# Performance work log

Hardware: AMD Instinct MI355X
Metric: run time of the kernel (lower is better)

The kernel has to match this reference:

```python
import math
import jax, jax.numpy as jnp
from jax import lax

D_MODEL = 1024
BATCH = 8
SEQ = 8192
DEPTH = 2
DEC_BATCH = 32
DEC_SEQ = 16
PAST_LEN = 2048

CHUNK = 64
Q_BLOCK = 128
DA_HEADS = 8
DA_HEAD_DIM = 64
DA_K_ROW = 2 * DA_HEAD_DIM
DA_V_DIM = 2 * DA_HEAD_DIM
ROPE_DIM = DA_HEAD_DIM // 4
ROPE_THETA = 500000.0
GLA_HEADS = 4
GLA_DK = D_MODEL // 2 // GLA_HEADS
GLA_DV = D_MODEL // GLA_HEADS
GLA_RANK = 16
GLA_GATE_NORM = 16.0
D_FF = 2816
CONV_W = 3
EPS = 1e-6
DA_QK = DA_HEADS * 2 * DA_HEAD_DIM
DA_V = DA_HEADS * DA_V_DIM
GLA_QK = GLA_HEADS * GLA_DK
GLA_V = GLA_HEADS * GLA_DV
D_IN = 2 * DA_QK + DA_V + 2 * GLA_QK + 2 * GLA_V + GLA_RANK + 2 * D_MODEL


def _rmsnorm(x, w):
    xf = x.astype(jnp.float32)
    y = xf * lax.rsqrt(jnp.mean(xf * xf, axis=-1, keepdims=True) + EPS)
    return (y * w.astype(jnp.float32)).astype(x.dtype)


def _rope(x, pos):
    half = ROPE_DIM // 2
    inv = ROPE_THETA ** (-jnp.arange(half, dtype=jnp.float32) * 2.0 / ROPE_DIM)
    ang = pos.astype(jnp.float32)[:, None] * inv[None, :]
    cos = jnp.cos(ang)[None, :, None, None, :].astype(x.dtype)
    sin = jnp.sin(ang)[None, :, None, None, :].astype(x.dtype)
    x1 = x[..., :half]
    x2 = x[..., half:ROPE_DIM]
    return jnp.concatenate([x1 * cos - x2 * sin, x2 * cos + x1 * sin, x[..., ROPE_DIM:]], axis=-1)


def _diff_weights(s, lam):
    p = jax.nn.softmax(s, axis=-1)
    return p[:, :, 0] - lam * p[:, :, 1]


def _diff_attn_prompt(q, k, v, lam):
    B, S = q.shape[0], q.shape[1]
    nb = S // Q_BLOCK
    qb = jnp.moveaxis(q.reshape(B, nb, Q_BLOCK, DA_HEADS, 2, DA_HEAD_DIM), 1, 0)
    kpos = jnp.arange(S)
    vf = v.astype(jnp.float32)
    scale = DA_HEAD_DIM ** -0.5

    def block(args):
        qi, bi = args
        s = jnp.einsum('bqhcd,bkhcd->bhcqk', qi, k).astype(jnp.float32) * scale
        qpos = bi * Q_BLOCK + jnp.arange(Q_BLOCK)
        limit = (qpos // CHUNK + 1) * CHUNK
        mask = kpos[None, :] < limit[:, None]
        s = jnp.where(mask, s, -jnp.inf)
        w = _diff_weights(s, lam)
        return jnp.einsum('bhqk,bkhd->bqhd', w, vf)

    o = lax.map(block, (qb, jnp.arange(nb)))
    return jnp.moveaxis(o, 0, 1).reshape(B, S, DA_HEADS, DA_V_DIM)


def _diff_attn_sample(q, k_all, v_all, lam):
    s = jnp.einsum('bqhcd,bkhcd->bhcqk', q, k_all).astype(jnp.float32) * (DA_HEAD_DIM ** -0.5)
    w = _diff_weights(s, lam)
    return jnp.einsum('bhqk,bkhd->bqhd', w, v_all.astype(jnp.float32))


def _gla_chunk(S, inp):
    q, k, v, g = inp
    C = q.shape[2]
    b = jnp.cumsum(g, axis=2)
    o_inter = jnp.einsum('bhtk,bhkv->bhtv', q * jnp.exp(b), S)
    causal = jnp.tril(jnp.ones((C, C), dtype=bool))
    rel = b[:, :, :, None, :] - b[:, :, None, :, :]
    decay = jnp.exp(jnp.where(causal[:, :, None], rel, -jnp.inf))
    A = jnp.sum(q[:, :, :, None, :] * k[:, :, None, :, :] * decay, axis=-1)
    o = o_inter + jnp.einsum('bhts,bhsv->bhtv', A, v)
    b_last = b[:, :, -1:, :]
    S_new = (jnp.exp(b_last[:, :, 0, :])[..., None] * S
             + jnp.einsum('bhsk,bhsv->bhkv', k * jnp.exp(b_last - b), v))
    return S_new, o


def _gla(q, k, v, g, S0):
    B, H, L = q.shape[0], q.shape[1], q.shape[2]
    C = CHUNK if L % CHUNK == 0 else L
    n = L // C

    def split(t):
        return jnp.moveaxis(t.reshape(B, H, n, C, t.shape[-1]), 2, 0)

    S, o = lax.scan(_gla_chunk, S0, (split(q), split(k), split(v), split(g)))
    o = jnp.moveaxis(o, 0, 2).reshape(B, H, L, GLA_DV)
    return o, S


def _layer(x, pos, kv_past, S0, conv_past, li, w_in, w_gk2, b_gk2, lq1, lk1, lq2, lk2,
           da_norm_w, gla_norm_w, w_o, pre_mix_w, post_mix_w, pre_ffn_w, post_ffn_w,
           w_up, conv_w, conv_b, w_down):
    B, L = x.shape[0], x.shape[1]
    f32 = jnp.float32
    xn = _rmsnorm(x, pre_mix_w)
    proj = xn @ w_in
    sizes = (DA_QK, DA_QK, DA_V, GLA_QK, GLA_QK, GLA_V, GLA_V, GLA_RANK, D_MODEL)
    cuts = []
    acc = 0
    for sz in sizes:
        acc += sz
        cuts.append(acc)
    qa, ka, va, qg, kg, vg, rg, lr, ga, gb = jnp.split(proj, cuts, axis=-1)

    qa = _rope(qa.reshape(B, L, DA_HEADS, 2, DA_HEAD_DIM), pos)
    ka = _rope(ka.reshape(B, L, DA_HEADS, 2, DA_HEAD_DIM), pos)
    va = va.reshape(B, L, DA_HEADS, DA_V_DIM)
    lam_init = 0.8 - 0.6 * math.exp(-0.3 * li)
    lam = (jnp.exp(jnp.sum(lq1.astype(f32) * lk1.astype(f32)))
           - jnp.exp(jnp.sum(lq2.astype(f32) * lk2.astype(f32))) + lam_init)
    if kv_past is None:
        oa = _diff_attn_prompt(qa, ka, va, lam)
    else:
        k_past, v_past = kv_past
        P = k_past.shape[1]
        k_all = jnp.concatenate(
            [k_past.reshape(B, P, DA_HEADS, 2, DA_HEAD_DIM).astype(ka.dtype), ka], axis=1)
        v_all = jnp.concatenate([v_past.astype(va.dtype), va], axis=1)
        oa = _diff_attn_sample(qa, k_all, v_all, lam)
    oa = (_rmsnorm(oa, da_norm_w) * (1.0 - lam_init)).reshape(B, L, D_MODEL).astype(x.dtype)
    new_k = ka.reshape(B, L, DA_HEADS, DA_K_ROW)
    new_v = va

    def heads(t, d):
        return t.reshape(B, L, GLA_HEADS, d).transpose(0, 2, 1, 3).astype(f32)

    gk = jax.nn.log_sigmoid((lr @ w_gk2 + b_gk2).astype(f32)) / GLA_GATE_NORM
    og, S_new = _gla(heads(qg, GLA_DK) * (GLA_DK ** -0.5), heads(kg, GLA_DK),
                     heads(vg, GLA_DV), heads(gk, GLA_DK), S0.astype(f32))
    og = og.transpose(0, 2, 1, 3)
    og = _rmsnorm(og, gla_norm_w) * jax.nn.silu(rg.astype(f32)).reshape(B, L, GLA_HEADS, GLA_DV)
    ob = og.reshape(B, L, D_MODEL).astype(x.dtype)

    merged = jax.nn.sigmoid(ga) * oa + jax.nn.sigmoid(gb) * ob
    h = x + _rmsnorm(merged @ w_o, post_mix_w)

    hn = _rmsnorm(h, pre_ffn_w)
    u, g = jnp.split(hn @ w_up, [D_FF], axis=-1)
    gpad = jnp.concatenate([conv_past.astype(g.dtype), g], axis=1)
    gc = conv_b + sum(conv_w[j] * gpad[:, j:j + L] for j in range(CONV_W))
    ffn = (jax.nn.gelu(gc, approximate=True) * u) @ w_down
    out = h + _rmsnorm(ffn, post_ffn_w)
    return out, new_k, new_v, S_new, gpad[:, -(CONV_W - 1):]


def setup_inputs(seed: int = 0) -> dict:
    key = jax.random.key(seed)
    ks = jax.random.split(key, 32)
    nrm = jax.random.normal
    f32 = jnp.float32
    return {
        "x_prompt": nrm(ks[0], (BATCH, SEQ, D_MODEL), f32),
        "x_sample": nrm(ks[1], (DEC_BATCH, DEC_SEQ, D_MODEL), f32),
        "cache_k": nrm(ks[2], (DEPTH, DEC_BATCH, PAST_LEN, DA_HEADS, DA_K_ROW), f32),
        "cache_v": nrm(ks[3], (DEPTH, DEC_BATCH, PAST_LEN, DA_HEADS, DA_V_DIM), f32),
        "state_gla": nrm(ks[4], (DEPTH, DEC_BATCH, GLA_HEADS, GLA_DK, GLA_DV), f32),
        "state_conv": nrm(ks[5], (DEPTH, DEC_BATCH, CONV_W - 1, D_FF), f32),
        "w_in": nrm(ks[6], (DEPTH, D_MODEL, D_IN), f32) * D_MODEL ** -0.5,
        "w_gk2": nrm(ks[7], (DEPTH, GLA_RANK, GLA_QK), f32) * GLA_RANK ** -0.5,
        "b_gk2": nrm(ks[8], (DEPTH, GLA_QK), f32) * 0.1,
        "lambda_q1": nrm(ks[9], (DEPTH, DA_HEAD_DIM), f32) * 0.1,
        "lambda_k1": nrm(ks[10], (DEPTH, DA_HEAD_DIM), f32) * 0.1,
        "lambda_q2": nrm(ks[11], (DEPTH, DA_HEAD_DIM), f32) * 0.1,
        "lambda_k2": nrm(ks[12], (DEPTH, DA_HEAD_DIM), f32) * 0.1,
        "da_norm_w": 1.0 + 0.05 * nrm(ks[13], (DEPTH, DA_V_DIM), f32),
        "gla_norm_w": 1.0 + 0.05 * nrm(ks[14], (DEPTH, GLA_DV), f32),
        "w_o": nrm(ks[15], (DEPTH, D_MODEL, D_MODEL), f32) * D_MODEL ** -0.5,
        "pre_mix_w": 1.0 + 0.05 * nrm(ks[16], (DEPTH, D_MODEL), f32),
        "post_mix_w": 1.0 + 0.05 * nrm(ks[17], (DEPTH, D_MODEL), f32),
        "pre_ffn_w": 1.0 + 0.05 * nrm(ks[18], (DEPTH, D_MODEL), f32),
        "post_ffn_w": 1.0 + 0.05 * nrm(ks[19], (DEPTH, D_MODEL), f32),
        "w_up": nrm(ks[20], (DEPTH, D_MODEL, 2 * D_FF), f32) * D_MODEL ** -0.5,
        "conv_w": nrm(ks[21], (DEPTH, CONV_W, D_FF), f32) * CONV_W ** -0.5,
        "conv_b": nrm(ks[22], (DEPTH, D_FF), f32) * 0.02,
        "w_down": nrm(ks[23], (DEPTH, D_FF, D_MODEL), f32) * D_FF ** -0.5,
    }


def reference(x_prompt, x_sample, cache_k, cache_v, state_gla, state_conv,
              w_in, w_gk2, b_gk2, lambda_q1, lambda_k1, lambda_q2, lambda_k2,
              da_norm_w, gla_norm_w, w_o, pre_mix_w, post_mix_w, pre_ffn_w, post_ffn_w,
              w_up, conv_w, conv_b, w_down):
    B, S = x_prompt.shape[0], x_prompt.shape[1]
    L = x_sample.shape[1]
    P = cache_k.shape[2]
    pos_p = jnp.arange(S)
    pos_s = P + jnp.arange(L)
    hp, hs = x_prompt, x_sample
    kp_l, vp_l, sp_l, cp_l = [], [], [], []
    ks_l, vs_l, ss_l, cs_l = [], [], [], []
    for li in range(DEPTH):
        params = (w_in[li], w_gk2[li], b_gk2[li], lambda_q1[li], lambda_k1[li],
                  lambda_q2[li], lambda_k2[li], da_norm_w[li], gla_norm_w[li], w_o[li],
                  pre_mix_w[li], post_mix_w[li], pre_ffn_w[li], post_ffn_w[li],
                  w_up[li], conv_w[li], conv_b[li], w_down[li])
        S0_p = jnp.zeros((B, GLA_HEADS, GLA_DK, GLA_DV), jnp.float32)
        conv0_p = jnp.zeros((B, CONV_W - 1, D_FF), x_prompt.dtype)
        hp, kp, vp, sp, cp = _layer(hp, pos_p, None, S0_p, conv0_p, li, *params)
        hs, kn, vn, sn, cn = _layer(hs, pos_s, (cache_k[li], cache_v[li]),
                                    state_gla[li], state_conv[li], li, *params)
        kp_l.append(kp); vp_l.append(vp); sp_l.append(sp); cp_l.append(cp)
        ks_l.append(kn); vs_l.append(vn); ss_l.append(sn.astype(state_gla.dtype)); cs_l.append(cn)
    return (hp, hs,
            jnp.stack(kp_l), jnp.stack(vp_l), jnp.stack(sp_l), jnp.stack(cp_l),
            jnp.stack(ks_l), jnp.stack(vs_l), jnp.stack(ss_l), jnp.stack(cs_l))
```

## Files before the change

### kernel.hip

```cpp
#include <hip/hip_runtime.h>
#include <cstdio>
#include <cstdint>
#include <cmath>
__device__ __forceinline__ int opaque_tid() { int t = threadIdx.x; asm volatile("" : "+v"(t)); return t; }
namespace pg8 {
#define PG8_LAS __attribute__((address_space(3)))
typedef unsigned short bf16_t;
typedef short bf16x8 __attribute__((ext_vector_type(8)));
typedef float f32x4 __attribute__((ext_vector_type(4)));
typedef unsigned u32x4 __attribute__((ext_vector_type(4)));
constexpr int BM = 256, BK = 64, HALF = 128, HTB = HALF * BK * 2  , STAGE_BYTES = 8 * HTB, NXCD = 8, WGM = 8;

__host__ __device__ __forceinline__ int lds_byte(int r, int c) { const int st = (r >> 4) * 2 + (c >> 5), rr = r & 15, cc = c & 31, ob = rr * 64 + cc * 2; return st * 1024 + (ob ^ (((ob >> 9) & 1) << 5)); }
__host__ __device__ __forceinline__ void stage_rc(int b, int& R, int& C) { const int st = b / 1024, sb = b % 1024, swz = sb ^ (((sb >> 9) & 1) << 5); R = (st >> 1) * 16 + swz / 64; C = (st & 1) * 32 + (swz % 64) / 2; }
__host__ __device__ __forceinline__ int perm32(int rho) { const int n = rho >> 4, i = rho & 15; return 8 * (i >> 2) + 4 * n + (i & 3); }

struct Unit { int pm, pn, ko; };
struct Gemm { const __attribute__((address_space(1))) bf16_t* A; const __attribute__((address_space(1))) bf16_t* Bt; int M, N, K, ld; };

struct StaticOrder {
    int nM, nN, nwg, G, c;
    __host__ __device__ void init(int M, int N, int G_, int c_) { nM = M / BM; nN = N / BM; nwg = nM * nN; G = G_; c = c_; }
    __host__ __device__ bool next(int i, Unit& u) const {
        const long L = (long)i * G + c; if (L >= nwg) return false;
        int wgid = (int)L; { const int q = nwg / NXCD, r = nwg % NXCD, xcd = wgid % NXCD, off = wgid / NXCD; wgid = (xcd < r ? xcd * (q + 1) : r * (q + 1) + (xcd - r) * q) + off; }
        const int nig = WGM * nN, gid = wgid / nig, fm = gid * WGM, gsz = (nM - fm) < WGM ? (nM - fm) : WGM;
        u.pm = fm + ((wgid % nig) % gsz); u.pn = (wgid % nig) / gsz; u.ko = 0; return true;
    }
    __device__ __forceinline__ void a_ready(const Unit&) const {}
    __device__ __forceinline__ void done(const Unit&) const {}
};

__device__ __forceinline__ unsigned cvt_pk_bf16(float lo, float hi) { unsigned r; asm volatile("v_cvt_pk_bf16_f32 %0, %1, %2" : "=v"(r) : "v"(lo), "v"(hi)); return r; }
template <class Epi, class Sched, bool ALIGN_EPI = false, bool SP2 = false>
__device__ __forceinline__ void gemm_phase(PG8_LAS unsigned char* lds, const Gemm g, const Sched& S, const Epi& E) {
    const int tid = opaque_tid(), wid = __builtin_amdgcn_readfirstlane(tid >> 6), lane = tid & 63, wr = wid >> 2, wc = wid & 3, fr = lane & 15, fq = lane >> 4;
    const int K = g.ld, nt = g.K / BK;
    unsigned voffA[2], voffB[2];
#pragma unroll
    for (int i = 0; i < 2; ++i) { int R, C; stage_rc(tid * 16 + i * 8192, R, C); const int Rb = Epi::PERM ? ((R & ~31) + perm32(R & 31)) : R;
        voffA[i] = (unsigned)(R * K + C) * 2u; voffB[i] = (unsigned)(Rb * K + C) * 2u; }
    const size_t kstep = (size_t)(BK * 2);
    const size_t hstep = (size_t)HALF * K * 2;
    const size_t tstep = 2 * hstep;
    const unsigned ldsw = (unsigned)wid * 1024u;
    const int aoff = lds_byte(wr * 64 + fr, fq * 8), boff = lds_byte(wc * 32 + fr, fq * 8);
#define PG8_SA(b, h) (((b) * 2 + (h)) * HTB)
#define PG8_SB(b, h) ((4 + (b) * 2 + (h)) * HTB)
#define PG8_STAGE(bufoff, gbase, voff) do { _Pragma("unroll") for (int _i = 0; _i < 2; ++_i) \
        __builtin_amdgcn_global_load_lds((const unsigned*)((const char*)(gbase) + (voff)[_i]), (PG8_LAS unsigned*)(lds + (bufoff) + ldsw + _i * 8192), 16, 0, 0); } while (0)
#define PG8_LDA(dst, b, h) do { _Pragma("unroll") for (int m = 0; m < 4; ++m) _Pragma("unroll") for (int k = 0; k < 2; ++k) dst[m][k] = *(const PG8_LAS bf16x8*)(lds + PG8_SA(b, h) + aoff + m * 2048 + k * 1024); } while (0)
#define PG8_LDB(dst, b, h) do { _Pragma("unroll") for (int n = 0; n < 2; ++n) _Pragma("unroll") for (int k = 0; k < 2; ++k) dst[n][k] = *(const PG8_LAS bf16x8*)(lds + PG8_SB(b, h) + boff + n * 2048 + k * 1024); } while (0)
#define PG8_MMA(ai, bj, At, Bt) do { __builtin_amdgcn_s_setprio(1); _Pragma("unroll") for (int m = 0; m < 4; ++m) _Pragma("unroll") for (int n = 0; n < 2; ++n) _Pragma("unroll") for (int k = 0; k < 2; ++k) \
        acc[ai][bj][m][n] = __builtin_amdgcn_mfma_f32_16x16x32_bf16(Bt[n][k], At[m][k], acc[ai][bj][m][n], 0, 0, 0); __builtin_amdgcn_s_setprio(0); } while (0)
#define PG8_WAIT_V(n) asm volatile("s_waitcnt vmcnt(" #n ")" ::: "memory")
#define PG8_WAIT_L(n) asm volatile("s_waitcnt lgkmcnt(" #n ")" ::: "memory")
#define PG8_BAR __builtin_amdgcn_s_barrier()
#define PG8_SCHED __builtin_amdgcn_sched_barrier(0)
    Unit cur, nxt; int ui = 0;
    if (!S.next(0, cur)) return;
    f32x4 acc[2][2][4][2];
#pragma unroll
    for (int a = 0; a < 2; ++a)
#pragma unroll
        for (int b = 0; b < 2; ++b)
#pragma unroll
            for (int m = 0; m < 4; ++m)
#pragma unroll
                for (int n = 0; n < 2; ++n) acc[a][b][m][n] = (f32x4){0.f, 0.f, 0.f, 0.f};
    bf16x8 At[4][2], B0[2][2], B1[2][2];
    const char* cA = (const char*)g.A + (size_t)cur.pm * tstep + (size_t)cur.ko * 2; const char* cB = (const char*)g.Bt + (size_t)cur.pn * tstep + (size_t)cur.ko * 2;
    S.a_ready(cur);
    if constexpr (SP2) {
        PG8_STAGE(PG8_SB(0, 0), cB, voffB); PG8_STAGE(PG8_SB(0, 1), cB + hstep, voffB); PG8_STAGE(PG8_SA(0, 0), cA, voffA); PG8_STAGE(PG8_SA(0, 1), cA + hstep, voffA);
        if (wr == 1) PG8_BAR;
        PG8_WAIT_V(2); PG8_BAR;
        PG8_STAGE(PG8_SB(1, 0), cB + kstep, voffB); PG8_STAGE(PG8_SA(1, 0), cA + kstep, voffA); PG8_STAGE(PG8_SB(1, 1), cB + hstep + kstep, voffB);
        PG8_WAIT_V(6); PG8_BAR;
    } else {
        PG8_STAGE(PG8_SB(0, 0), cB, voffB); PG8_STAGE(PG8_SA(0, 0), cA, voffA); PG8_STAGE(PG8_SB(0, 1), cB + hstep, voffB); PG8_STAGE(PG8_SA(0, 1), cA + hstep, voffA);
        if (wr == 1) PG8_BAR;
        PG8_WAIT_V(4); PG8_BAR;
        PG8_STAGE(PG8_SB(1, 0), cB + kstep, voffB); PG8_STAGE(PG8_SA(1, 0), cA + kstep, voffA); PG8_STAGE(PG8_SB(1, 1), cB + hstep + kstep, voffB);
        PG8_WAIT_V(6); PG8_BAR;
    }
    for (;;) {
        const bool has_next = S.next(ui + 1, nxt);
        const char* nA = has_next ? (const char*)g.A + (size_t)nxt.pm * tstep + (size_t)nxt.ko * 2 : cA; const char* nB = has_next ? (const char*)g.Bt + (size_t)nxt.pn * tstep + (size_t)nxt.ko * 2 : cB;
        for (int t = 0; t < nt; t += 2) {
            const bool last = (t == nt - 2);
            const char* a1 = cA + (size_t)(t + 1) * kstep;
            const char* a2 = last ? nA : cA + (size_t)(t + 2) * kstep; const char* b2 = last ? nB : cB + (size_t)(t + 2) * kstep;
            const char* a3 = a2 + kstep; const char* b3 = b2 + kstep;
            if (last && has_next) S.a_ready(nxt);
            if constexpr (SP2) {
            PG8_LDB(B0, 0, 0); PG8_LDB(B1, 0, 1); PG8_SCHED; PG8_LDA(At, 0, 0); PG8_STAGE(PG8_SA(1, 1), a1 + hstep, voffA);
            PG8_WAIT_V(8); PG8_WAIT_L(0); PG8_BAR; PG8_MMA(0, 0, At, B0); PG8_MMA(0, 1, At, B1); PG8_BAR; PG8_SCHED;
            PG8_LDA(At, 0, 1); PG8_STAGE(PG8_SB(0, 0), b2, voffB); PG8_STAGE(PG8_SB(0, 1), b2 + hstep, voffB); PG8_STAGE(PG8_SA(0, 0), a2, voffA);
            PG8_WAIT_V(8); PG8_WAIT_L(0); PG8_BAR; PG8_MMA(1, 0, At, B0); PG8_MMA(1, 1, At, B1); PG8_BAR; PG8_SCHED;
            PG8_LDB(B0, 1, 0); PG8_LDB(B1, 1, 1); PG8_SCHED; PG8_LDA(At, 1, 0); PG8_STAGE(PG8_SA(0, 1), a2 + hstep, voffA);
            PG8_WAIT_V(8); PG8_WAIT_L(0); PG8_BAR; PG8_MMA(0, 0, At, B0); PG8_MMA(0, 1, At, B1); PG8_BAR; PG8_SCHED;
            PG8_LDA(At, 1, 1); PG8_STAGE(PG8_SB(1, 0), b3, voffB); PG8_STAGE(PG8_SB(1, 1), b3 + hstep, voffB); PG8_STAGE(PG8_SA(1, 0), a3, voffA);
            PG8_WAIT_V(8); PG8_WAIT_L(0); PG8_BAR; PG8_MMA(1, 0, At, B0); PG8_MMA(1, 1, At, B1); PG8_BAR; PG8_SCHED;
            } else {
            PG8_LDB(B0, 0, 0); PG8_SCHED; PG8_LDA(At, 0, 0); PG8_STAGE(PG8_SA(1, 1), a1 + hstep, voffA);
            PG8_WAIT_L(8); PG8_BAR; PG8_WAIT_L(0); PG8_MMA(0, 0, At, B0); PG8_BAR; PG8_SCHED;
            PG8_LDB(B1, 0, 1); PG8_STAGE(PG8_SB(0, 0), b2, voffB);
            PG8_BAR; PG8_WAIT_L(0); PG8_MMA(0, 1, At, B1); PG8_BAR;
            PG8_LDA(At, 0, 1); PG8_STAGE(PG8_SA(0, 0), a2, voffA);
            PG8_BAR; PG8_WAIT_L(0); PG8_MMA(1, 0, At, B0); PG8_BAR; PG8_SCHED;
// ... 810 lines not shown
            for (int e = 0; e < 4; ++e) p[off + e * 256] = S[kb][4 * g4 + e];
            off += 8 * 256; asm volatile("" : "+v"(off)); }
}
__device__ __forceinline__ void gla_load_state(const GAS float* p, f32x16 (&S)[4], int w, int r32, int hi) {
    unsigned off = (unsigned)(4 * hi * 256 + 32 * w + r32);
#pragma unroll
    for (int kb = 0; kb < 4; ++kb)
#pragma unroll
        for (int g4 = 0; g4 < 4; ++g4) {
#pragma unroll
            for (int e = 0; e < 4; ++e) S[kb][4 * g4 + e] = p[off + e * 256];
            off += 8 * 256; asm volatile("" : "+v"(off)); }
}

template <int XIN, int XOUT>
__device__ __forceinline__ void rowpass(const GAS bf16* tmp, const GAS float* part, int nks, const GAS float* xin_p, const GAS float* xin_s, const GAS bf16* rs_in, GAS float* xout, GAS bf16* rs_out,
                                        const GAS float* wpost, const GAS float* wnext, GAS bf16* xn, int gw, int ngw, int lane) {
    f32x4 gp[4], gn[4];
#pragma unroll
    for (int j = 0; j < 4; ++j) { gp[j] = *((const GAS f32x4*)wpost + lane + 64 * j); gn[j] = xn ? *((const GAS f32x4*)wnext + lane + 64 * j) : (f32x4){0.f, 0.f, 0.f, 0.f}; }
    u32x2 tq[4], tq_n[4]; f32x4 xq[4], xq_n[4]; u32x2 xb[4], xb_n[4];
#define RP_LOAD(mm, T, XF, XB) do { \
        if ((mm) < MP) { const GAS u32x2* tr_ = (const GAS u32x2*)(tmp + (size_t)(mm) * DM) + lane; _Pragma("unroll") for (int j = 0; j < 4; ++j) T[j] = tr_[64 * j]; } \
        if (XIN == 0) { const GAS f32x4* xr_ = (const GAS f32x4*)(((mm) < MP) ? xin_p + (size_t)(mm) * DM : xin_s + (size_t)((mm) - MP) * DM) + lane; _Pragma("unroll") for (int j = 0; j < 4; ++j) XF[j] = xr_[64 * j]; } \
        else { const GAS u32x2* xr_ = (const GAS u32x2*)(rs_in + (size_t)(mm) * DM) + lane; _Pragma("unroll") for (int j = 0; j < 4; ++j) XB[j] = xr_[64 * j]; } } while (0)
    int m = gw;
    if (m < MT) RP_LOAD(m, tq, xq, xb);
    for (; m < MT; m += ngw) {
        const int mn = m + ngw;
        if (mn < MT) RP_LOAD(mn, tq_n, xq_n, xb_n);
        f32x4 tv[4], xv[4]; float s = 0.f;
#pragma unroll
        for (int j = 0; j < 4; ++j) {
            if (m < MP) tv[j] = (f32x4){bflo(tq[j].x), bfhi(tq[j].x), bflo(tq[j].y), bfhi(tq[j].y)};
            else { f32x4 a_ = {0.f, 0.f, 0.f, 0.f}; for (int ks = 0; ks < nks; ++ks) a_ = a_ + *((const GAS f32x4*)(part + ((size_t)ks * MS + (m - MP)) * DM) + lane + 64 * j); tv[j] = a_; }
            xv[j] = (XIN == 0) ? xq[j] : (f32x4){bflo(xb[j].x), bfhi(xb[j].x), bflo(xb[j].y), bfhi(xb[j].y)};
            s += (tv[j].x * tv[j].x + tv[j].y * tv[j].y) + (tv[j].z * tv[j].z + tv[j].w * tv[j].w); }
        const float r1 = frsq(wave_sum(s) * (1.f / DM) + EPS);
        float s2 = 0.f;
#pragma unroll
        for (int j = 0; j < 4; ++j) { xv[j] = xv[j] + tv[j] * r1 * gp[j]; s2 += (xv[j].x * xv[j].x + xv[j].y * xv[j].y) + (xv[j].z * xv[j].z + xv[j].w * xv[j].w); }
        if (XOUT == 0) { GAS f32x4* orow = (GAS f32x4*)(xout + (size_t)m * DM) + lane;
#pragma unroll
            for (int j = 0; j < 4; ++j) orow[64 * j] = xv[j]; }
        else { GAS u32x2* orow = (GAS u32x2*)(rs_out + (size_t)m * DM) + lane;
#pragma unroll
            for (int j = 0; j < 4; ++j) { u32x2 o; o.x = pk2(xv[j].x, xv[j].y); o.y = pk2(xv[j].z, xv[j].w); orow[64 * j] = o; } }
        if (xn) {
            const float r2 = frsq(wave_sum(s2) * (1.f / DM) + EPS);
            GAS u32x2* o8 = (GAS u32x2*)(xn + (size_t)m * DM) + lane;
#pragma unroll
            for (int j = 0; j < 4; ++j) { const f32x4 g = gn[j]; u32x2 o; o.x = pk2(xv[j].x * r2 * g.x, xv[j].y * r2 * g.y); o.y = pk2(xv[j].z * r2 * g.z, xv[j].w * r2 * g.w); o8[64 * j] = o; }
        }
#pragma unroll
        for (int j = 0; j < 4; ++j) { tq[j] = tq_n[j]; xq[j] = xq_n[j]; xb[j] = xb_n[j]; }
    }
#undef RP_LOAD
}
__device__ __forceinline__ float gelu_tanh(float x) {
    const float u = 0.7978845608028654f * (x + 0.044715f * x * x * x);
    const float e = __expf(2.f * u);
    const float th = 1.f - 2.f * frcp(e + 1.f);
    return 0.5f * x * (1.f + th);
}
__device__ __forceinline__ void act_pass(const GAS bf16* UG, GAS bf16* ACT, const GAS float* convw, const GAS float* convb, const GAS float* sconv  ,
                                         GAS float* cout_p, GAS float* cout_s, int vcu, int G, int tid) {
    if (tid >= DFF / 8) return;
    const int c = tid * 8;
    float w0[8], w1[8], w2[8], cb[8];
#pragma unroll
    for (int e = 0; e < 8; ++e) { w0[e] = convw[c + e]; w1[e] = convw[DFF + c + e]; w2[e] = convw[2 * DFF + c + e]; cb[e] = convb[c + e]; }
    for (int strip = vcu; strip < MT / 16; strip += G) {
        const int m0 = strip * 16; const bool sample = (m0 >= MP);
        float gm2[8], gm1[8];
        if (sample) { const int b = (m0 - MP) >> 4; const GAS float* sc = sconv + (size_t)b * 2 * DFF + c;
#pragma unroll
            for (int e = 0; e < 8; ++e) { gm2[e] = sc[e]; gm1[e] = sc[DFF + e]; } }
        else if ((m0 & (SEQ - 1)) == 0) {
#pragma unroll
            for (int e = 0; e < 8; ++e) { gm2[e] = 0.f; gm1[e] = 0.f; } }
        else { const u32x4 a = *(const GAS u32x4*)(UG + (size_t)(m0 - 2) * 5632 + DFF + c), bq = *(const GAS u32x4*)(UG + (size_t)(m0 - 1) * 5632 + DFF + c);
#pragma unroll
            for (int e = 0; e < 4; ++e) { gm2[2 * e] = bflo(a[e]); gm2[2 * e + 1] = bfhi(a[e]); gm1[2 * e] = bflo(bq[e]); gm1[2 * e + 1] = bfhi(bq[e]); } }
#pragma unroll 4
        for (int i = 0; i < 16; ++i) {
            const size_t m = (size_t)m0 + i;
            const u32x4 uu = *(const GAS u32x4*)(UG + m * 5632 + c), gg = *(const GAS u32x4*)(UG + m * 5632 + DFF + c);
            float g0[8], res[8];
#pragma unroll
            for (int e = 0; e < 4; ++e) { g0[2 * e] = bflo(gg[e]); g0[2 * e + 1] = bfhi(gg[e]); }
#pragma unroll
            for (int e = 0; e < 8; ++e) { const float uv = (e & 1) ? bfhi(uu[e >> 1]) : bflo(uu[e >> 1]);
                const float gc = cb[e] + w0[e] * gm2[e] + w1[e] * gm1[e] + w2[e] * g0[e]; res[e] = gelu_tanh(gc) * uv; gm2[e] = gm1[e]; gm1[e] = g0[e]; }
            u32x4 o; o.x = pk2(res[0], res[1]); o.y = pk2(res[2], res[3]); o.z = pk2(res[4], res[5]); o.w = pk2(res[6], res[7]);
            *(GAS u32x4*)(ACT + m * DFF + c) = o;
        }
        if (sample) { const int b = (m0 - MP) >> 4; GAS float* co = cout_s + (size_t)b * 2 * DFF + c;
#pragma unroll
            for (int e = 0; e < 8; ++e) { co[e] = gm2[e]; co[DFF + e] = gm1[e]; } }
        else if ((m0 & (SEQ - 1)) == SEQ - 16) { const int b = m0 >> 13; GAS float* co = cout_p + (size_t)b * 2 * DFF + c;
#pragma unroll
            for (int e = 0; e < 8; ++e) { co[e] = gm2[e]; co[DFF + e] = gm1[e]; } }
    }
}

__device__ __forceinline__ void kv_out_rows(const GAS bf16* KA, const GAS bf16* VA, GAS float* kp, GAS float* vp, GAS float* ks, GAS float* vs, int r0, int r1, int wave, int lane) {
    for (int m = r0 + wave; m < r1; m += NWAVES) {
        const GAS u32x4* kr = (const GAS u32x4*)(KA + (size_t)m * DM) + 2 * lane; const GAS u32x4* vr = (const GAS u32x4*)(VA + (size_t)m * DM) + 2 * lane;
        const u32x4 k0 = kr[0], k1 = kr[1], v0 = vr[0], v1 = vr[1];
        GAS f32x4* ko = (GAS f32x4*)((m < MP ? kp + (size_t)m * DM : ks + (size_t)(m - MP) * DM)) + 4 * lane;
        GAS f32x4* vo = (GAS f32x4*)((m < MP ? vp + (size_t)m * DM : vs + (size_t)(m - MP) * DM)) + 4 * lane;
        __builtin_nontemporal_store(((f32x4){bflo(k0.x), bfhi(k0.x), bflo(k0.y), bfhi(k0.y)}), ko);     __builtin_nontemporal_store(((f32x4){bflo(k0.z), bfhi(k0.z), bflo(k0.w), bfhi(k0.w)}), ko + 1);
        __builtin_nontemporal_store(((f32x4){bflo(k1.x), bfhi(k1.x), bflo(k1.y), bfhi(k1.y)}), ko + 2); __builtin_nontemporal_store(((f32x4){bflo(k1.z), bfhi(k1.z), bflo(k1.w), bfhi(k1.w)}), ko + 3);
        __builtin_nontemporal_store(((f32x4){bflo(v0.x), bfhi(v0.x), bflo(v0.y), bfhi(v0.y)}), vo);     __builtin_nontemporal_store(((f32x4){bflo(v0.z), bfhi(v0.z), bflo(v0.w), bfhi(v0.w)}), vo + 1);
        __builtin_nontemporal_store(((f32x4){bflo(v1.x), bfhi(v1.x), bflo(v1.y), bfhi(v1.y)}), vo + 2); __builtin_nontemporal_store(((f32x4){bflo(v1.z), bfhi(v1.z), bflo(v1.w), bfhi(v1.w)}), vo + 3);
    }
}

__global__ void __launch_bounds__(NWAVES * 64, 2) mega_fwd(Args args) {
#define AIN(i) ((const GAS float*)args.in[i])
    extern __shared__ __attribute__((aligned(16))) unsigned char lds_raw[];
    LAS unsigned char* lds = (LAS unsigned char*)lds_raw;
    volatile LAS unsigned* MISC = (volatile LAS unsigned*)(lds + MISC_OFF);
    const int tid0 = threadIdx.x;
    const int G0 = gridDim.x; const int bx0 = blockIdx.x; const int vcu0 = (G0 % 8 == 0) ? (bx0 % 8) * (G0 / 8) + bx0 / 8 : bx0;
    GAS unsigned char* ws0 = (GAS unsigned char*)args.ws;
#define OPQ() GAS unsigned char* ws = ws0; GAS float* out = out0; asm volatile("" : "+s"(ws), "+s"(out)); int G = G0, bx = bx0, vcu = vcu0; asm volatile("" : "+s"(G), "+s"(bx), "+s"(vcu)); const int NGW = G * NWAVES; (void)NGW; (void)bx; const int tid = opaque_tid(), lane = tid & 63, wave = __builtin_amdgcn_readfirstlane(tid >> 6), gw = vcu * NWAVES + wave; (void)gw; (void)lane
#define GRID_BAR() xcd_barrier_ni(bar.bar, bar.x, bar.st)
    for (int u = tid0; u < (LDS_BYTES - MISC_OFF) / 4; u += NWAVES * 64) ((LAS unsigned*)(lds + MISC_OFF))[u] = 0u;
    __syncthreads();
    XcdBarrier bar = xcd_barrier_post((unsigned*)args.ws + CW_BAR, MISC + 8);
    (void)args.ph_lo;
#ifndef PHMASK
#define PHMASK 0xfffff
#endif
#define IN(k) true
#define EN(i) ((PHMASK >> (i)) & 1)
#ifndef REPMASK
#define REPMASK 0
#endif
#define REP(i) ((REPMASK >> (i)) & 1)
#ifndef NOFOLD
#define NOFOLD 0
#endif
    GAS float* const out0 = (GAS float*)args.out;

    if (EN(0) && IN(0)) { OPQ(); GAS bf16* const XN = (GAS bf16*)(ws + WS_XN);
        LAS float* scr = (LAS float*)(lds + wave * 16384);
        for (int li = 0; li < DEPTH; ++li) {
            GAS unsigned char* wl = ws + WS_W + (size_t)li * W_LAYER;
            const GAS float* w_in = AIN(I_WIN) + (size_t)li * DM * DIN; const GAS float* w_gk2 = AIN(I_WGK2) + (size_t)li * 16 * 512;
            const GAS float* w_o = AIN(I_WO) + (size_t)li * DM * DM; const GAS float* w_up = AIN(I_WUP) + (size_t)li * DM * 2 * DFF; const GAS float* w_dn = AIN(I_WDOWN) + (size_t)li * DFF * DM;
            constexpr int IT_IN = (NIN / 32) * 16, IT_O = 32 * 16, IT_UP = (2 * DFF / 32) * 16, IT_DN = 32 * (DFF / 64);
            for (int it = gw; it < IT_IN + IT_O + IT_UP + IT_DN; it += NGW) {
                int r = it;
                if (r < IT_IN) { const int nb = r >> 4, kb = r & 15;
                    if (nb < 192) transpose_item(w_in, DIN, DM, (GAS bf16*)(wl + W_IN), scr, kb, 32 * nb, 32 * nb, lane, nullptr);
                    else if (nb < 256) transpose_item(w_in, DIN, DM, (GAS bf16*)(wl + W_IN), scr, kb, 32 * nb + 16, 32 * nb, lane, nullptr);
                    else transpose_item(w_in, DIN, DM, (GAS bf16*)(wl + W_IN), scr, kb, 32 * (nb - 256), 32 * nb, lane, w_gk2);
                    continue; }
                r -= IT_IN;
                if (r < IT_O) { transpose_item(w_o, DM, DM, (GAS bf16*)(wl + W_O), scr, r & 15, 32 * (r >> 4), 32 * (r >> 4), lane, nullptr); continue; }
                r -= IT_O;
                if (r < IT_UP) { transpose_item(w_up, 2 * DFF, DM, (GAS bf16*)(wl + W_UP), scr, r & 15, 32 * (r >> 4), 32 * (r >> 4), lane, nullptr); continue; }
                r -= IT_UP;
                { const int nb = r / (DFF / 64), kb = r % (DFF / 64); transpose_item(w_dn, DM, DFF, (GAS bf16*)(wl + W_DN), scr, kb, 32 * nb, 32 * nb, lane, nullptr); }
            }
        }
        for (int i = vcu * 512 + tid; i < SEQ * 8; i += G * 512) { const int pos = i >> 3, f = i & 7; float sn, cs; sincos_acc((float)pos * args.inv_freq[f], sn, cs);
            ((GAS float*)(ws + WS_ROPE))[pos * 16 + f] = cs; ((GAS float*)(ws + WS_ROPE))[pos * 16 + 8 + f] = sn; }
        for (int m = gw; m < MT; m += NGW) { const GAS float* xrow = (m < MP) ? AIN(I_XP) + (size_t)m * DM : AIN(I_XS) + (size_t)(m - MP) * DM;
            rms_row_to_bf16(xrow, AIN(I_PREMIX), XN + (size_t)m * DM, lane); }
        GRID_BAR();
    }

    for (int li = 0; li < DEPTH; ++li) {
        const int pb = 1 + li * 16;
        if (EN(1) && IN(pb + 0)) { OPQ(); GAS unsigned char* wl = ws + WS_W + (size_t)li * W_LAYER; GAS bf16* const XN = (GAS bf16*)(ws + WS_XN); const GAS float* rope = (const GAS float*)(ws + WS_ROPE);
          for (int rep = 0; rep < ((REP(1) && li == 0) ? 2 : 1); ++rep) {
            pg8::Gemm g{(const GAS pg8::bf16_t*)XN, (const GAS pg8::bf16_t*)(wl + W_IN), MT, NIN, DM, DM}; pg8::StaticOrder S; S.init(MT, NIN, G, bx);
            EpiIn E{ws, out + O_KP + (size_t)li * MP * DM, out + O_VP + (size_t)li * MP * DM, out + O_KS + (size_t)li * MS * DM, out + O_VS + (size_t)li * MS * DM, rope, AIN(I_BGK2) + li * 512};
            pg8::gemm_phase<EpiIn, pg8::StaticOrder, true, true>(lds, g, S, E);
            GRID_BAR();
          }
        }
        if (EN(2) && IN(pb + 1)) { OPQ(); GAS unsigned char* wl = ws + WS_W + (size_t)li * W_LAYER; GAS bf16* const XN = (GAS bf16*)(ws + WS_XN); const GAS float* rope = (const GAS float*)(ws + WS_ROPE);
          for (int rep = 0; rep < ((REP(2) && li == 0) ? 2 : 1); ++rep) {
            float lam, onem;
            { const float a = wave_sum(AIN(I_LQ1)[li * 64 + lane] * AIN(I_LK1)[li * 64 + lane]), c = wave_sum(AIN(I_LQ2)[li * 64 + lane] * AIN(I_LK2)[li * 64 + lane]);
              const float lam_init = 0.8f - 0.6f * expf(-0.3f * (float)li); lam = expf(a) - expf(c) + lam_init; onem = 1.0f - lam_init; }
            const GAS bf16* QA = (const GAS bf16*)(ws + WS_QA); const GAS bf16* KA = (const GAS bf16*)(ws + WS_KA); const GAS bf16* VA = (const GAS bf16*)(ws + WS_VA);
            const GAS float* nw = AIN(I_DANW) + li * 128;
            for (int rp = 0; rp < ((REP(10) && li == 0) ? 2 : 1); ++rp)
            if (EN(10)) for (int un = vcu; un < DB * 8; un += G)
                attn_unit<1>(lds, QA, KA, VA, (GAS bf16*)(ws + WS_OA), AIN(I_CK) + (size_t)li * DB * PAST * DM, AIN(I_CV) + (size_t)li * DB * PAST * DM, un >> 3, un & 7, 0, lam, onem, nw);
            for (int rp = 0; rp < ((REP(11) && li == 0) ? 2 : 1); ++rp)
            if (EN(11)) for (int it = vcu; it < 256; it += G) {
                GlaP P{(const GAS bf16*)(ws + WS_QG), (const GAS bf16*)(ws + WS_KG), (const GAS bf16*)(ws + WS_VG), (const GAS bf16*)(ws + WS_GK), nullptr, nullptr, nullptr, nullptr, nullptr, nullptr};
                f32x16 S[4];
#pragma unroll
                for (int kb = 0; kb < 4; ++kb)
#pragma unroll
                    for (int r = 0; r < 16; ++r) S[kb][r] = 0.f;
                float ds0 = 0.f, ds1 = 0.f;
                const int bh = it >> 3, grp = it & 7;
                gla_run<false, 0>(lds, P, (size_t)(bh >> 2) * SEQ + grp * 1024, bh & 3, 16, S, ds0, ds1);
                gla_store_state((GAS float*)(ws + WS_SLOC) + (size_t)it * 32768, S, wave, lane & 31, lane >> 5);
                if (wave == 0) { GAS float* dg = (GAS float*)(ws + WS_DG) + it * 128 + 2 * lane; dg[0] = __expf(ds0); dg[1] = __expf(ds1); }
            }
            if (EN(12)) for (int pi = vcu; pi < 2048; pi += G) {
                const int bh = (pi % 256) >> 2, s = (pi & 3) + 4 * (pi / 256);
                attn_prompt_unit(lds, QA, KA, VA, (GAS bf16*)(ws + WS_OA), bh >> 3, bh & 7, 63 - s, lam, onem, nw);
                attn_prompt_unit(lds, QA, KA, VA, (GAS bf16*)(ws + WS_OA), bh >> 3, bh & 7, s, lam, onem, nw);
            }
            GRID_BAR();
          }
        }
        if (EN(3) && IN(pb + 2)) { OPQ(); GAS unsigned char* wl = ws + WS_W + (size_t)li * W_LAYER; GAS bf16* const XN = (GAS bf16*)(ws + WS_XN); const GAS float* rope = (const GAS float*)(ws + WS_ROPE);
          for (int rep = 0; rep < ((REP(3) && li == 0) ? 2 : 1); ++rep) {
            GlaP P{(const GAS bf16*)(ws + WS_QG), (const GAS bf16*)(ws + WS_KG), (const GAS bf16*)(ws + WS_VG), (const GAS bf16*)(ws + WS_GK), (const GAS bf16*)(ws + WS_RG), (const GAS bf16*)(ws + WS_GA), (const GAS bf16*)(ws + WS_GB),
                   (const GAS bf16*)(ws + WS_OA), (GAS bf16*)(ws + WS_QA), AIN(I_GLANW) + li * 256};
            const int r32 = lane & 31, hh = lane >> 5;
            if (EN(13)) for (int it = vcu; it < 256; it += G) {
                const int bh = it >> 3, grp = it & 7;
                f32x16 S[4];
#pragma unroll
                for (int kb = 0; kb < 4; ++kb)
#pragma unroll
                    for (int r = 0; r < 16; ++r) S[kb][r] = 0.f;
                for (int j = 0; j < (NOFOLD ? 0 : grp); ++j) {
                    const GAS float* dg = (const GAS float*)(ws + WS_DG) + (size_t)(bh * 8 + j) * 128 + 4 * hh; const GAS float* sl = (const GAS float*)(ws + WS_SLOC) + (size_t)(bh * 8 + j) * 32768;
                    unsigned off = (unsigned)(4 * hh * 256 + 32 * wave + r32);
#pragma unroll
                    for (int kb = 0; kb < 4; ++kb)
#pragma unroll
                        for (int g4 = 0; g4 < 4; ++g4) { const f32x4 d4 = *(const GAS f32x4*)(dg + 32 * kb + 8 * g4);
#pragma unroll
                            for (int e = 0; e < 4; ++e) S[kb][4 * g4 + e] = S[kb][4 * g4 + e] * d4[e] + sl[off + e * 256];
                            off += 8 * 256; asm volatile("" : "+v"(off)); }
                }
                float ds0 = 0.f, ds1 = 0.f;
                gla_run<true, 0>(lds, P, (size_t)(bh >> 2) * SEQ + grp * 1024, bh & 3, 16, S, ds0, ds1);
                if (grp == 7) gla_store_state(out + O_GP + ((size_t)li * 32 + bh) * 32768, S, wave, r32, hh);
            }
            if (EN(14)) for (int it = vcu; it < DB * 4; it += G) {
                const int b = it >> 2, h = it & 3;
                const GAS float* s0 = AIN(I_SG) + ((size_t)li * DB * 4 + it) * 32768;
                f32x16 S[4];
                gla_load_state(s0, S, wave, r32, hh);
                float ds0 = 0.f, ds1 = 0.f;
                gla_run<true, 1>(lds, P, (size_t)MP + b * 16, h, 1, S, ds0, ds1);
                gla_store_state(out + O_GS + ((size_t)li * DB * 4 + it) * 32768, S, wave, r32, hh);
            }
            GRID_BAR();
          }
        }
        if (EN(4) && IN(pb + 3)) { OPQ(); GAS unsigned char* wl = ws + WS_W + (size_t)li * W_LAYER; GAS bf16* const XN = (GAS bf16*)(ws + WS_XN); const GAS float* rope = (const GAS float*)(ws + WS_ROPE);
          for (int rep = 0; rep < ((REP(4) && li == 0) ? 2 : 1); ++rep) {
            pg8::Gemm g{(const GAS pg8::bf16_t*)(ws + WS_QA), (const GAS pg8::bf16_t*)(wl + W_O), MP, DM, DM, DM}; pg8::StaticOrder S; S.init(MP, DM, G, bx);
            EpiB16 E{(GAS bf16*)(ws + WS_TMP), DM};
            pg8::gemm_phase<EpiB16, pg8::StaticOrder, true, true>(lds, g, S, E);
            { pg8::Gemm g2{(const GAS pg8::bf16_t*)(ws + WS_QA), (const GAS pg8::bf16_t*)(wl + W_O), MT, DM, 256, DM}; SplitOrder S2{G, bx, DM / 256, 256};
              EpiPart E2{(GAS float*)(ws + WS_PART), 256};
// ... 70 lines not shown
```

Before: 10.82 ms.

## Prefetch rows in conv and pre-norm loops, rotate GEMM N-tile order per group

```diff
diff --git a/kernel.hip b/kernel.hip
--- a/kernel.hip
+++ b/kernel.hip
@@ -19,13 +19,13 @@
 struct Gemm { const __attribute__((address_space(1))) bf16_t* A; const __attribute__((address_space(1))) bf16_t* Bt; int M, N, K, ld; };
 
 struct StaticOrder {
-    int nM, nN, nwg, G, c;
-    __host__ __device__ void init(int M, int N, int G_, int c_) { nM = M / BM; nN = N / BM; nwg = nM * nN; G = G_; c = c_; }
+    int nM, nN, nwg, G, c, rot;
+    __host__ __device__ void init(int M, int N, int G_, int c_, int rot_ = 0) { nM = M / BM; nN = N / BM; nwg = nM * nN; G = G_; c = c_; rot = rot_; }
     __host__ __device__ bool next(int i, Unit& u) const {
         const long L = (long)i * G + c; if (L >= nwg) return false;
         int wgid = (int)L; { const int q = nwg / NXCD, r = nwg % NXCD, xcd = wgid % NXCD, off = wgid / NXCD; wgid = (xcd < r ? xcd * (q + 1) : r * (q + 1) + (xcd - r) * q) + off; }
         const int nig = WGM * nN, gid = wgid / nig, fm = gid * WGM, gsz = (nM - fm) < WGM ? (nM - fm) : WGM;
-        u.pm = fm + ((wgid % nig) % gsz); u.pn = (wgid % nig) / gsz; u.ko = 0; return true;
+        u.pm = fm + ((wgid % nig) % gsz); u.pn = ((wgid % nig) / gsz + rot * gid) % nN; u.ko = 0; return true;
     }
     __device__ __forceinline__ void a_ready(const Unit&) const {}
     __device__ __forceinline__ void done(const Unit&) const {}
@@ -1002,18 +1002,28 @@
         else { const u32x4 a = *(const GAS u32x4*)(UG + (size_t)(m0 - 2) * 5632 + DFF + c), bq = *(const GAS u32x4*)(UG + (size_t)(m0 - 1) * 5632 + DFF + c);
 #pragma unroll
             for (int e = 0; e < 4; ++e) { gm2[2 * e] = bflo(a[e]); gm2[2 * e + 1] = bfhi(a[e]); gm1[2 * e] = bflo(bq[e]); gm1[2 * e + 1] = bfhi(bq[e]); } }
-#pragma unroll 4
-        for (int i = 0; i < 16; ++i) {
-            const size_t m = (size_t)m0 + i;
-            const u32x4 uu = *(const GAS u32x4*)(UG + m * 5632 + c), gg = *(const GAS u32x4*)(UG + m * 5632 + DFF + c);
-            float g0[8], res[8];
-#pragma unroll
-            for (int e = 0; e < 4; ++e) { g0[2 * e] = bflo(gg[e]); g0[2 * e + 1] = bfhi(gg[e]); }
-#pragma unroll
-            for (int e = 0; e < 8; ++e) { const float uv = (e & 1) ? bfhi(uu[e >> 1]) : bflo(uu[e >> 1]);
-                const float gc = cb[e] + w0[e] * gm2[e] + w1[e] * gm1[e] + w2[e] * g0[e]; res[e] = gelu_tanh(gc) * uv; gm2[e] = gm1[e]; gm1[e] = g0[e]; }
-            u32x4 o; o.x = pk2(res[0], res[1]); o.y = pk2(res[2], res[3]); o.z = pk2(res[4], res[5]); o.w = pk2(res[6], res[7]);
-            *(GAS u32x4*)(ACT + m * DFF + c) = o;
+        u32x4 ub[2][8], gb[2][8];
+#pragma unroll
+        for (int i = 0; i < 8; ++i) { ub[0][i] = *(const GAS u32x4*)(UG + (size_t)(m0 + i) * 5632 + c); gb[0][i] = *(const GAS u32x4*)(UG + (size_t)(m0 + i) * 5632 + DFF + c); }
+#pragma unroll
+        for (int hb = 0; hb < 2; ++hb) {
+            if (hb == 0) {
+#pragma unroll
+                for (int i = 0; i < 8; ++i) { ub[1][i] = *(const GAS u32x4*)(UG + (size_t)(m0 + 8 + i) * 5632 + c); gb[1][i] = *(const GAS u32x4*)(UG + (size_t)(m0 + 8 + i) * 5632 + DFF + c); }
+            }
+#pragma unroll
+            for (int i = 0; i < 8; ++i) {
+                const size_t m = (size_t)m0 + 8 * hb + i;
+                const u32x4 uu = ub[hb][i], gg = gb[hb][i];
+                float g0[8], res[8];
+#pragma unroll
+                for (int e = 0; e < 4; ++e) { g0[2 * e] = bflo(gg[e]); g0[2 * e + 1] = bfhi(gg[e]); }
+#pragma unroll
+                for (int e = 0; e < 8; ++e) { const float uv = (e & 1) ? bfhi(uu[e >> 1]) : bflo(uu[e >> 1]);
+                    const float gc = cb[e] + w0[e] * gm2[e] + w1[e] * gm1[e] + w2[e] * g0[e]; res[e] = gelu_tanh(gc) * uv; gm2[e] = gm1[e]; gm1[e] = g0[e]; }
+                u32x4 o; o.x = pk2(res[0], res[1]); o.y = pk2(res[2], res[3]); o.z = pk2(res[4], res[5]); o.w = pk2(res[6], res[7]);
+                *(GAS u32x4*)(ACT + m * DFF + c) = o;
+            }
         }
         if (sample) { const int b = (m0 - MP) >> 4; GAS float* co = cout_s + (size_t)b * 2 * DFF + c;
 #pragma unroll
@@ -1089,8 +1099,25 @@
         }
         for (int i = vcu * 512 + tid; i < SEQ * 8; i += G * 512) { const int pos = i >> 3, f = i & 7; float sn, cs; sincos_acc((float)pos * args.inv_freq[f], sn, cs);
             ((GAS float*)(ws + WS_ROPE))[pos * 16 + f] = cs; ((GAS float*)(ws + WS_ROPE))[pos * 16 + 8 + f] = sn; }
-        for (int m = gw; m < MT; m += NGW) { const GAS float* xrow = (m < MP) ? AIN(I_XP) + (size_t)m * DM : AIN(I_XS) + (size_t)(m - MP) * DM;
-            rms_row_to_bf16(xrow, AIN(I_PREMIX), XN + (size_t)m * DM, lane); }
+        { f32x4 gpm[4], xc[4], xnx[4];
+#pragma unroll
+          for (int j = 0; j < 4; ++j) gpm[j] = *((const GAS f32x4*)AIN(I_PREMIX) + lane + 64 * j);
+#define P0_LOAD(mm, X) do { const GAS f32x4* xr_ = (const GAS f32x4*)(((mm) < MP) ? AIN(I_XP) + (size_t)(mm) * DM : AIN(I_XS) + (size_t)((mm) - MP) * DM) + lane; _Pragma("unroll") for (int j = 0; j < 4; ++j) X[j] = xr_[64 * j]; } while (0)
+          int m = gw; if (m < MT) P0_LOAD(m, xc);
+          for (; m < MT; m += NGW) {
+              if (m + NGW < MT) P0_LOAD(m + NGW, xnx);
+              float sq = 0.f;
+#pragma unroll
+              for (int j = 0; j < 4; ++j) sq += (xc[j].x * xc[j].x + xc[j].y * xc[j].y) + (xc[j].z * xc[j].z + xc[j].w * xc[j].w);
+              const float rstd = frsq(wave_sum(sq) * (1.f / DM) + EPS);
+              GAS u32x2* o8 = (GAS u32x2*)(XN + (size_t)m * DM) + lane;
+#pragma unroll
+              for (int j = 0; j < 4; ++j) { u32x2 o; o.x = pk2(xc[j].x * rstd * gpm[j].x, xc[j].y * rstd * gpm[j].y); o.y = pk2(xc[j].z * rstd * gpm[j].z, xc[j].w * rstd * gpm[j].w); o8[64 * j] = o; }
+#pragma unroll
+              for (int j = 0; j < 4; ++j) xc[j] = xnx[j];
+          }
+#undef P0_LOAD
+        }
         GRID_BAR();
     }
 
@@ -1098,7 +1125,7 @@
         const int pb = 1 + li * 16;
         if (EN(1) && IN(pb + 0)) { OPQ(); GAS unsigned char* wl = ws + WS_W + (size_t)li * W_LAYER; GAS bf16* const XN = (GAS bf16*)(ws + WS_XN); const GAS float* rope = (const GAS float*)(ws + WS_ROPE);
           for (int rep = 0; rep < ((REP(1) && li == 0) ? 2 : 1); ++rep) {
-            pg8::Gemm g{(const GAS pg8::bf16_t*)XN, (const GAS pg8::bf16_t*)(wl + W_IN), MT, NIN, DM, DM}; pg8::StaticOrder S; S.init(MT, NIN, G, bx);
+            pg8::Gemm g{(const GAS pg8::bf16_t*)XN, (const GAS pg8::bf16_t*)(wl + W_IN), MT, NIN, DM, DM}; pg8::StaticOrder S; S.init(MT, NIN, G, bx, 4);
             EpiIn E{ws, out + O_KP + (size_t)li * MP * DM, out + O_VP + (size_t)li * MP * DM, out + O_KS + (size_t)li * MS * DM, out + O_VS + (size_t)li * MS * DM, rope, AIN(I_BGK2) + li * 512};
             pg8::gemm_phase<EpiIn, pg8::StaticOrder, true, true>(lds, g, S, E);
             GRID_BAR();
```

New measurement: 10.62 ms. No clear change (-1.9%).
